# Kernel tuning notes

Hardware: AMD Instinct MI355X
Metric: run time of the kernel (lower is better)

The kernel has to match this reference:

```python
"""Two layers of a bidirectional hybrid encoder trunk with parallel gated token mixers.

Each layer (sandwich RMSNorm + adaLN conditioning on every sub-layer):
  1. half-step SwiGLU FFN (macaron, residual weight 1/2)
  2. parallel token mixing: one combined input projection whose columns are
     partitioned into four mixers plus four per-channel branch gates:
       A  multi-head latent attention (low-rank q / kv, decoupled rotary key)
       B  Conformer convolution module (GLU -> depthwise conv 31 -> LayerNorm -> swish -> pointwise)
       C  multi-scale centred mean pooling (windows 2/4/8/16) minus identity, per-group linear, per-channel scale
       D  FNet: real part of the 2-D DFT over (positions, group channels), then a linear map
     each branch is mapped to D_MODEL, merged by sigmoid gates, then one output projection
  3. half-step SwiGLU FFN (macaron, residual weight 1/2)

Inputs: x (BATCH, SEQ, D_MODEL) f32, c (BATCH, D_MODEL) f32, stacked per-layer weights.
Output: (BATCH, SEQ, D_MODEL).
"""
import jax, jax.numpy as jnp
from jax import lax

D_MODEL = 1024
BATCH = 4
SEQ = 8192
DEPTH = 2

D_FF = 2816
FFN_HALF = 0.5
N_HEADS = 8
Q_LORA = 352
KV_LORA = 128
QK_NOPE = 64
QK_ROPE = 32
V_HEAD = 64
ROPE_THETA = 10000.0
Q_BLOCK = 128
CONV_CH = 256
CONV_WIDTH = 31
POOL_WINDOWS = (2, 4, 8, 16)
POOL_GROUPS = 4
POOL_GC = 128
FNET_GROUPS = 4
FNET_GC = 128
N_BRANCH = 4
W_A = Q_LORA + KV_LORA + QK_ROPE
W_B = 2 * CONV_CH
W_C = POOL_GROUPS * POOL_GC
W_D = FNET_GROUPS * FNET_GC
W_MIX = W_A + W_B + W_C + W_D
W_IN = W_MIX + N_BRANCH * D_MODEL
N_SUB = 3
N_MOD = 3 * N_SUB
EPS = 1e-6


def rmsnorm(x, g):
    x32 = x.astype(jnp.float32)
    y = x32 * lax.rsqrt(jnp.mean(x32 * x32, axis=-1, keepdims=True) + EPS)
    return (y * g.astype(jnp.float32)).astype(x.dtype)


def layernorm(x, g, b):
    x32 = x.astype(jnp.float32)
    mu = jnp.mean(x32, axis=-1, keepdims=True)
    xc = x32 - mu
    y = xc * lax.rsqrt(jnp.mean(xc * xc, axis=-1, keepdims=True) + EPS)
    return (y * g.astype(jnp.float32) + b.astype(jnp.float32)).astype(x.dtype)


def modulate(h, shift, scale):
    return h * (1 + scale[:, None, :]) + shift[:, None, :]


def swiglu(h, w_in, w_out):
    gu = h @ w_in
    g, u = jnp.split(gu, 2, axis=-1)
    return (jax.nn.silu(g) * u) @ w_out


def rope_tables(seq, dim):
    pos = jnp.arange(seq, dtype=jnp.float32)
    inv = ROPE_THETA ** (-jnp.arange(0, dim, 2, dtype=jnp.float32) / dim)
    ang = pos[:, None] * inv[None, :]
    return jnp.cos(ang), jnp.sin(ang)


def apply_rope(x, cos, sin):
    x1, x2 = jnp.split(x, 2, axis=-1)
    c = cos.astype(x.dtype)
    s = sin.astype(x.dtype)
    return jnp.concatenate([x1 * c - x2 * s, x1 * s + x2 * c], axis=-1)


def dense_attention(q, k, v):
    B, S, H, Dq = q.shape
    nb = S // Q_BLOCK
    qb = q.reshape(B, nb, Q_BLOCK, H, Dq).transpose(1, 0, 2, 3, 4)
    sm_scale = Dq ** -0.5

    def one_block(qblk):
        s = jnp.einsum('bqhd,bkhd->bhqk', qblk, k).astype(jnp.float32) * sm_scale
        p = jax.nn.softmax(s, axis=-1).astype(v.dtype)
        return jnp.einsum('bhqk,bkhd->bqhd', p, v)

    o = lax.map(one_block, qb)
    return o.transpose(1, 0, 2, 3, 4).reshape(B, S, H, v.shape[-1])


def mla_mixer(za, q_norm_g, w_uq, kv_norm_g, w_ukv, w_a):
    B, S, _ = za.shape
    cq = za[..., :Q_LORA]
    ckv = za[..., Q_LORA:Q_LORA + KV_LORA]
    kr = za[..., Q_LORA + KV_LORA:]
    cos, sin = rope_tables(S, QK_ROPE)
    q = (rmsnorm(cq, q_norm_g) @ w_uq).reshape(B, S, N_HEADS, QK_NOPE + QK_ROPE)
    q_nope, q_rope = q[..., :QK_NOPE], q[..., QK_NOPE:]
    q_rope = apply_rope(q_rope, cos[:, None, :], sin[:, None, :])
    kv = (rmsnorm(ckv, kv_norm_g) @ w_ukv).reshape(B, S, N_HEADS, QK_NOPE + V_HEAD)
    k_nope, v = kv[..., :QK_NOPE], kv[..., QK_NOPE:]
    k_rope = apply_rope(kr, cos, sin)
    k_rope = jnp.broadcast_to(k_rope[:, :, None, :], (B, S, N_HEADS, QK_ROPE))
    qf = jnp.concatenate([q_nope, q_rope], axis=-1)
    kf = jnp.concatenate([k_nope, k_rope], axis=-1)
    o = dense_attention(qf, kf, v).reshape(B, S, N_HEADS * V_HEAD)
    return o @ w_a


def conv_mixer(zb, conv_w, conv_b, ln_g, ln_b, w_b):
    a, gt = jnp.split(zb, 2, axis=-1)
    u = a * jax.nn.sigmoid(gt)
    pad = CONV_WIDTH // 2
    y = lax.conv_general_dilated(
        u, conv_w[:, None, :].astype(u.dtype), window_strides=(1,), padding=[(pad, pad)],
        dimension_numbers=('NWC', 'WIO', 'NWC'), feature_group_count=CONV_CH) + conv_b
    y = jax.nn.silu(layernorm(y, ln_g, ln_b))
    return y @ w_b


def pool_mixer(zc, pool_w, pool_scale, w_c):
    B, S, _ = zc.shape
    ug = zc.reshape(B, S, POOL_GROUPS, POOL_GC)
    cs = jnp.cumsum(ug.astype(jnp.float32), axis=1)
    cs = jnp.pad(cs, ((0, 0), (1, 0), (0, 0), (0, 0)))
    t = jnp.arange(S)
    means = []
    for g, w in enumerate(POOL_WINDOWS):
        lo = w // 2
        hi = w - 1 - lo
        start = jnp.clip(t - lo, 0, S)
        end = jnp.clip(t + hi + 1, 0, S)
        win = cs[:, end, g] - cs[:, start, g]
        cnt = (end - start).astype(jnp.float32)[None, :, None]
        means.append(win / cnt)
    mean = jnp.stack(means, axis=2)
    d = (mean - ug.astype(jnp.float32)).astype(zc.dtype)
    y = jnp.einsum('bsgc,gcd->bsgd', d, pool_w).reshape(B, S, W_C) * pool_scale
    return y @ w_c


def fourier_mixer(zd, w_d):
    B, S, _ = zd.shape
    v = zd.astype(jnp.float32).reshape(B, S, FNET_GROUPS, FNET_GC)
    f = jnp.fft.fft2(v, axes=(1, 3), norm='ortho').real
    return f.astype(zd.dtype).reshape(B, S, W_D) @ w_d


def token_mixer(h, w_in, q_norm_g, w_uq, kv_norm_g, w_ukv, w_a, conv_w, conv_b,
                conv_ln_g, conv_ln_b, w_b, pool_w, pool_scale, w_c, w_d, w_out):
    B, S, D = h.shape
    z = h @ w_in
    za = z[..., :W_A]
    zb = z[..., W_A:W_A + W_B]
    zc = z[..., W_A + W_B:W_A + W_B + W_C]
    zd = z[..., W_A + W_B + W_C:W_MIX]
    gates = jax.nn.sigmoid(z[..., W_MIX:]).reshape(B, S, N_BRANCH, D)
    y_a = mla_mixer(za, q_norm_g, w_uq, kv_norm_g, w_ukv, w_a)
    y_b = conv_mixer(zb, conv_w, conv_b, conv_ln_g, conv_ln_b, w_b)
    y_c = pool_mixer(zc, pool_w, pool_scale, w_c)
    y_d = fourier_mixer(zd, w_d)
    merged = (gates[:, :, 0] * y_a + gates[:, :, 1] * y_b
              + gates[:, :, 2] * y_c + gates[:, :, 3] * y_d)
    return merged @ w_out


def setup_inputs(seed: int = 0) -> dict:
    key = jax.random.key(seed)
    ks = jax.random.split(key, 32)
    f32 = jnp.float32
    L, D = DEPTH, D_MODEL

    def nrm(k, shape, scale):
        return jax.random.normal(k, shape, f32) * scale

    return {
        "x": nrm(ks[0], (BATCH, SEQ, D), 1.0),
        "c": nrm(ks[1], (BATCH, D), 1.0),
        "ada_w": nrm(ks[2], (L, D, N_MOD * D), 0.5 * D ** -0.5),
        "ada_b": nrm(ks[3], (L, N_MOD * D), 0.02),
        "norm_g": 1.0 + nrm(ks[4], (L, 2 * N_SUB, D), 0.02),
        "ffn1_w_in": nrm(ks[5], (L, D, 2 * D_FF), D ** -0.5),
        "ffn1_w_out": nrm(ks[6], (L, D_FF, D), D_FF ** -0.5),
        "ffn2_w_in": nrm(ks[7], (L, D, 2 * D_FF), D ** -0.5),
        "ffn2_w_out": nrm(ks[8], (L, D_FF, D), D_FF ** -0.5),
        "w_in": nrm(ks[9], (L, D, W_IN), D ** -0.5),
        "q_norm_g": 1.0 + nrm(ks[10], (L, Q_LORA), 0.02),
        "w_uq": nrm(ks[11], (L, Q_LORA, N_HEADS * (QK_NOPE + QK_ROPE)), Q_LORA ** -0.5),
        "kv_norm_g": 1.0 + nrm(ks[12], (L, KV_LORA), 0.02),
        "w_ukv": nrm(ks[13], (L, KV_LORA, N_HEADS * (QK_NOPE + V_HEAD)), KV_LORA ** -0.5),
        "w_a": nrm(ks[14], (L, N_HEADS * V_HEAD, D), (N_HEADS * V_HEAD) ** -0.5),
        "conv_w": nrm(ks[15], (L, CONV_WIDTH, CONV_CH), CONV_WIDTH ** -0.5),
        "conv_b": nrm(ks[16], (L, CONV_CH), 0.02),
        "conv_ln_g": 1.0 + nrm(ks[17], (L, CONV_CH), 0.02),
        "conv_ln_b": nrm(ks[18], (L, CONV_CH), 0.02),
        "w_b": nrm(ks[19], (L, CONV_CH, D), CONV_CH ** -0.5),
        "pool_w": nrm(ks[20], (L, POOL_GROUPS, POOL_GC, POOL_GC), POOL_GC ** -0.5),
        "pool_scale": 1.0 + nrm(ks[21], (L, W_C), 0.1),
        "w_c": nrm(ks[22], (L, W_C, D), W_C ** -0.5),
        "w_d": nrm(ks[23], (L, W_D, D), W_D ** -0.5),
        "w_out": nrm(ks[24], (L, D, D), D ** -0.5),
    }


def reference(x, c, ada_w, ada_b, norm_g, ffn1_w_in, ffn1_w_out, ffn2_w_in, ffn2_w_out,
              w_in, q_norm_g, w_uq, kv_norm_g, w_ukv, w_a, conv_w, conv_b, conv_ln_g,
              conv_ln_b, w_b, pool_w, pool_scale, w_c, w_d, w_out):
    B = x.shape[0]
    c_act = jax.nn.silu(c)
    for l in range(DEPTH):
        mod = (c_act @ ada_w[l] + ada_b[l]).reshape(B, N_MOD, D_MODEL)
        h = modulate(rmsnorm(x, norm_g[l, 0]), mod[:, 0], mod[:, 1])
        y = rmsnorm(swiglu(h, ffn1_w_in[l], ffn1_w_out[l]), norm_g[l, 1])
        x = x + FFN_HALF * mod[:, 2][:, None, :] * y
        h = modulate(rmsnorm(x, norm_g[l, 2]), mod[:, 3], mod[:, 4])
        y = token_mixer(h, w_in[l], q_norm_g[l], w_uq[l], kv_norm_g[l], w_ukv[l], w_a[l],
                        conv_w[l], conv_b[l], conv_ln_g[l], conv_ln_b[l], w_b[l],
                        pool_w[l], pool_scale[l], w_c[l], w_d[l], w_out[l])
        x = x + mod[:, 5][:, None, :] * rmsnorm(y, norm_g[l, 3])
        h = modulate(rmsnorm(x, norm_g[l, 4]), mod[:, 6], mod[:, 7])
        y = rmsnorm(swiglu(h, ffn2_w_in[l], ffn2_w_out[l]), norm_g[l, 5])
        x = x + FFN_HALF * mod[:, 8][:, None, :] * y
    return x
```

## Files before the change

kernel.hip:

```cpp
#include <hip/hip_runtime.h>
#include <hip/hip_cooperative_groups.h>
#include <cstdio>
#include <cstdint>
namespace cg = cooperative_groups;
#ifndef DBG_MASK
#define DBG_MASK 0
#endif
namespace pg8 {
#define PG8_LAS __attribute__((address_space(3)))
typedef unsigned short bf16_t;
typedef short bf16x8 __attribute__((ext_vector_type(8)));
typedef float f32x4 __attribute__((ext_vector_type(4)));
typedef unsigned u32x4 __attribute__((ext_vector_type(4)));
constexpr int BM = 256, BK = 64, HALF = 128, HTB = HALF * BK * 2  , STAGE_BYTES = 8 * HTB, NXCD = 8, WGM = 8;

__host__ __device__ __forceinline__ int lds_byte(int r, int c) { const int st = (r >> 4) * 2 + (c >> 5), rr = r & 15, cc = c & 31, ob = rr * 64 + cc * 2; return st * 1024 + (ob ^ (((ob >> 9) & 1) << 5)); }
__host__ __device__ __forceinline__ void stage_rc(int b, int& R, int& C) { const int st = b / 1024, sb = b % 1024, swz = sb ^ (((sb >> 9) & 1) << 5); R = (st >> 1) * 16 + swz / 64; C = (st & 1) * 32 + (swz % 64) / 2; }
__host__ __device__ __forceinline__ int perm32(int rho) { const int n = rho >> 4, i = rho & 15; return 8 * (i >> 2) + 4 * n + (i & 3); }

struct Unit { int pm, pn; };
struct Gemm { const bf16_t* A; const bf16_t* Bt; int M, N, K; };

struct StaticOrder {
    int nM, nN, nwg, G, c;
// ... 263 lines not shown
            PG8_LDB(B0, 0, 0); PG8_LDB(B1, 0, 1); PG8_SCHED; PG8_LDA(At, 0, 0); PG8_STAGE(PG8_SA(1, 1), a1 + hstep, voffA);
            PG8_WAIT_V(8); PG8_WAIT_L(0); PG8_BAR; PG8_MMA(0, 0, At, B0); PG8_MMA(0, 1, At, B1); PG8_BAR; PG8_SCHED;
            PG8_LDA(At, 0, 1); PG8_STAGE(PG8_SB(0, 0), b2, voffB); PG8_STAGE(PG8_SB(0, 1), b2 + hstep, voffB); PG8_STAGE(PG8_SA(0, 0), a2, voffA);
            PG8_WAIT_V(8); PG8_WAIT_L(0); PG8_BAR; PG8_MMA(1, 0, At, B0); PG8_MMA(1, 1, At, B1); PG8_BAR; PG8_SCHED;
            PG8_LDB(B0, 1, 0); PG8_LDB(B1, 1, 1); PG8_SCHED; PG8_LDA(At, 1, 0); PG8_STAGE(PG8_SA(0, 1), a2 + hstep, voffA);
            PG8_WAIT_V(8); PG8_WAIT_L(0); PG8_BAR; PG8_MMA(0, 0, At, B0); PG8_MMA(0, 1, At, B1); PG8_BAR; PG8_SCHED;
            PG8_LDA(At, 1, 1); PG8_STAGE(PG8_SB(1, 0), b3, voffB); PG8_STAGE(PG8_SB(1, 1), b3 + hstep, voffB); PG8_STAGE(PG8_SA(1, 0), a3, voffA);
            PG8_WAIT_V(8); PG8_WAIT_L(0); PG8_BAR; PG8_MMA(1, 0, At, B0); PG8_MMA(1, 1, At, B1); PG8_BAR; PG8_SCHED;
            } else {
            PG8_LDB(B0, 0, 0); PG8_SCHED; PG8_LDA(At, 0, 0); PG8_STAGE(PG8_SA(1, 1), a1 + hstep, voffA);
            PG8_WAIT_L(8); PG8_BAR; PG8_WAIT_L(0); PG8_MMA(0, 0, At, B0); PG8_BAR; PG8_SCHED;
            PG8_LDB(B1, 0, 1); PG8_STAGE(PG8_SB(0, 0), b2, voffB);
            PG8_BAR; PG8_WAIT_L(0); PG8_MMA(0, 1, At, B1); PG8_BAR;
            PG8_LDA(At, 0, 1); PG8_STAGE(PG8_SA(0, 0), a2, voffA);
            PG8_BAR; PG8_WAIT_L(0); PG8_MMA(1, 0, At, B0); PG8_BAR; PG8_SCHED;
            PG8_STAGE(PG8_SB(0, 1), b2 + hstep, voffB);
            PG8_WAIT_V(6); PG8_BAR; PG8_MMA(1, 1, At, B1); PG8_BAR;
            PG8_LDB(B0, 1, 0); PG8_SCHED; PG8_LDA(At, 1, 0); PG8_STAGE(PG8_SA(0, 1), a2 + hstep, voffA);
            PG8_WAIT_L(8); PG8_BAR; PG8_WAIT_L(0); PG8_MMA(0, 0, At, B0); PG8_BAR; PG8_SCHED;
            PG8_LDB(B1, 1, 1); PG8_STAGE(PG8_SB(1, 0), b3, voffB);
            PG8_BAR; PG8_WAIT_L(0); PG8_MMA(0, 1, At, B1); PG8_BAR;
            PG8_LDA(At, 1, 1); PG8_STAGE(PG8_SA(1, 0), a3, voffA);
            PG8_BAR; PG8_WAIT_L(0); PG8_MMA(1, 0, At, B0); PG8_BAR; PG8_SCHED;
            PG8_STAGE(PG8_SB(1, 1), b3 + hstep, voffB);
            PG8_WAIT_V(6); PG8_BAR; PG8_MMA(1, 1, At, B1); PG8_BAR;
            }
        }
        if constexpr (ALIGN_EPI) { if (wr == 0) PG8_BAR; }
        if constexpr (!Epi::AFTER_DRAIN) { E(acc, cur, wr, wc, fr, fq); S.done(cur); }
        if (!has_next) break;
#pragma unroll
        for (int a = 0; a < 2; ++a)
#pragma unroll
            for (int b = 0; b < 2; ++b)
#pragma unroll
                for (int m = 0; m < 4; ++m)
#pragma unroll
                    for (int n = 0; n < 2; ++n) acc[a][b][m][n] = (f32x4){0.f, 0.f, 0.f, 0.f};
        cur = nxt; cA = nA; cB = nB; ++ui;
        if constexpr (ALIGN_EPI) { if (wr == 1) PG8_BAR; }
    }
    PG8_WAIT_V(0);
    if constexpr (!ALIGN_EPI) { if (wr == 0) PG8_BAR; }
    PG8_BAR;
    if constexpr (Epi::AFTER_DRAIN) { E.fused(acc, cur, wr, wc, fr, fq, lds, wid, lane); S.done(cur); }
#undef PG8_SA
#undef PG8_SB
#undef PG8_STAGE
#undef PG8_LDA
#undef PG8_LDB
#undef PG8_MMA
#undef PG8_WAIT_V
#undef PG8_WAIT_L
#undef PG8_BAR
#undef PG8_SCHED
}
}

#define DI __device__ __forceinline__
#define LAS __attribute__((address_space(3)))
typedef unsigned short bf16;
typedef unsigned v4u __attribute__((ext_vector_type(4)));
typedef unsigned v2u __attribute__((ext_vector_type(2)));
typedef float f32x4 __attribute__((ext_vector_type(4)));
typedef float f32x16 __attribute__((ext_vector_type(16)));
typedef short bf16x8 __attribute__((ext_vector_type(8)));
typedef short s16x4 __attribute__((ext_vector_type(4)));
using pg8::pk2; using pg8::bflo; using pg8::bfhi; using pg8::sigm;

constexpr int NWAVES = 8, NTHR = 512;
constexpr int DM = 1024, BATCH = 4, SEQ = 8192, T = BATCH * SEQ, DEPTH = 2, DFF = 2816;
constexpr int QL = 352, QLP = 384, KVL = 128, WIN = 6144, NMOD = 9;
constexpr float EPS = 1e-6f;
constexpr float C2 = 0.10206207261596577f * 1.4426950408889634f;
constexpr int LDS_BYTES = 131072 + 1024;

constexpr size_t MiB = 1u << 20;
constexpr size_t WS_MOD = 0;
constexpr size_t WS_COS = 512 * 1024, WS_SIN = 1 * MiB;
constexpr size_t WS_TW = 1536 * 1024;
constexpr size_t WS_WDFTC = 1792 * 1024;
constexpr size_t WS_WFFTA = 2 * MiB;
constexpr size_t WS_W64 = 2 * MiB + 256 * 1024;
constexpr size_t WS_W = 4 * MiB;
constexpr size_t W_FFN_IN = 0, W_FFN_OUT = 11 * MiB, W_FFN_STRIDE = 16 * MiB + 512 * 1024;
constexpr size_t W_MIXIN = 33 * MiB;
constexpr size_t W_UQ = 45 * MiB;
constexpr size_t W_UKV = 45 * MiB + 640 * 1024;
constexpr size_t W_A = 46 * MiB, W_B = 47 * MiB, W_C = 47 * MiB + 512 * 1024, W_D = 48 * MiB + 512 * 1024, W_OUT = 49 * MiB + 512 * 1024;
constexpr size_t WS_H = 56 * MiB;
constexpr size_t WS_O = 120 * MiB, WS_YB = 152 * MiB, WS_DP = 168 * MiB, WS_F = 200 * MiB;
constexpr size_t WS_TMP = 232 * MiB;
constexpr size_t WS_ACT = WS_TMP, WS_Y = 408 * MiB;
constexpr size_t WS_ZA = 232 * MiB, WS_U = 264 * MiB, WS_ZC = 280 * MiB, WS_ZD = 312 * MiB, WS_CQN = 344 * MiB, WS_CKVN = 368 * MiB, WS_KR = 376 * MiB;
constexpr size_t WS_Q = 380 * MiB, WS_KN = 428 * MiB, WS_VT = 460 * MiB;
constexpr size_t WS_ZT = 232 * MiB, WS_YP = 296 * MiB, WS_GATES = 232 * MiB;
constexpr size_t WS_END = 512 * MiB;

struct Args { const float* in[25]; float* out; unsigned char* ws; };

struct Ctx { int tid, lane, wave, G, bid; LAS unsigned char* lds; };

DI float wave_sum(float v) {
#pragma unroll
    for (int o = 1; o < 64; o <<= 1) v += __shfl_xor(v, o);
    return v;
}
DI void sincos_turns(double turns, float& sn, float& cs) {
    const double r = turns - __builtin_rint(turns);
    const double x = r * 6.283185307179586476925287, x2 = x * x;
    double ts = x, tc = 1.0, s = x, c = 1.0;
#pragma unroll 1
    for (int k = 1; k <= 14; ++k) { tc = -tc * x2 / (double)((2 * k - 1) * (2 * k)); c += tc; ts = -ts * x2 / (double)((2 * k) * (2 * k + 1)); s += ts; }
    sn = (float)s; cs = (float)c;
}

DI void transpose_item(const float* W, int Kreal, int N, bf16* WT, int Kpad, int mode, LAS float* scr, int item, int lane) {
    const int nblk = N / 32, kb = item / nblk, nb = item % nblk, k0 = 64 * kb, n0 = 32 * nb;
#pragma unroll 8
    for (int i = 0; i < 32; ++i) { const int kk = 2 * i + (lane >> 5); scr[kk * 33 + (lane & 31)] = (k0 + kk < Kreal) ? W[(size_t)(k0 + kk) * N + n0 + (lane & 31)] : 0.f; }
    asm volatile("s_waitcnt lgkmcnt(0)" ::: "memory");
    int r0;
    if (mode == 1) { const int half = N / 2; const int j = n0 >= half ? n0 - half : n0; r0 = (j >> 7) * 256 + (n0 >= half ? 128 : 0) + (j & 127); }
    else if (mode == 2) { if (n0 >= 512 && n0 < 1024) { const int j = (n0 - 512) & 255, gt = (n0 - 512) >> 8; r0 = 512 + (j >> 7) * 256 + gt * 128 + (j & 127); } else r0 = n0; }
    else if (mode == 3) { const int hd = n0 >> 7, c = n0 & 127; r0 = (c >= 64 ? 512 : 0) + hd * 64 + (c & 63); }
    else r0 = n0;
    const int c = lane & 7;
#pragma unroll
    for (int j = 0; j < 4; ++j) { const int n = (lane >> 3) + 8 * j; const LAS float* s = scr + (8 * c) * 33 + n;
        v4u o; o.x = pk2(s[0 * 33], s[1 * 33]); o.y = pk2(s[2 * 33], s[3 * 33]); o.z = pk2(s[4 * 33], s[5 * 33]); o.w = pk2(s[6 * 33], s[7 * 33]);
        *(v4u*)(WT + (size_t)(r0 + n) * Kpad + k0 + 8 * c) = o; }
    asm volatile("s_waitcnt lgkmcnt(0)" ::: "memory");
}

DI void convert_weights(const Ctx& F0, const Args& a, int l) {
    Ctx F = F0; asm volatile("" : "+v"(F.tid), "+v"(F.lane));
    LAS float* scr = (LAS float*)(F.lds + F.wave * 16384);
    bf16* Wb = (bf16*)(a.ws + WS_W);
    const int gw = F.bid * NWAVES + F.wave, NGW = F.G * NWAVES;
    constexpr int I_FI = 16 * 176, I_FO = 44 * 32, I_MI = 16 * 192, I_UQ = 6 * 24, I_UKV = 2 * 32, I_A = 8 * 32, I_B = 4 * 32, I_D = 8 * 32, I_O = 16 * 32;
    constexpr int NITEMS = 2 * I_FI + 2 * I_FO + I_MI + I_UQ + I_UKV + I_A + I_B + I_D + I_O;
    for (int it = gw; it < NITEMS; it += NGW) {
        int r = it;
        if (r < I_FI) { transpose_item(a.in[5] + (size_t)l * DM * 2 * DFF, DM, 2 * DFF, Wb + (W_FFN_IN) / 2, DM, 1, scr, r, F.lane); continue; } r -= I_FI;
        if (r < I_FI) { transpose_item(a.in[7] + (size_t)l * DM * 2 * DFF, DM, 2 * DFF, Wb + (W_FFN_STRIDE + W_FFN_IN) / 2, DM, 1, scr, r, F.lane); continue; } r -= I_FI;
        if (r < I_FO) { transpose_item(a.in[6] + (size_t)l * DFF * DM, DFF, DM, Wb + (W_FFN_OUT) / 2, DFF, 0, scr, r, F.lane); continue; } r -= I_FO;
        if (r < I_FO) { transpose_item(a.in[8] + (size_t)l * DFF * DM, DFF, DM, Wb + (W_FFN_STRIDE + W_FFN_OUT) / 2, DFF, 0, scr, r, F.lane); continue; } r -= I_FO;
        if (r < I_MI) { transpose_item(a.in[9] + (size_t)l * DM * WIN, DM, WIN, Wb + W_MIXIN / 2, DM, 2, scr, r, F.lane); continue; } r -= I_MI;
        if (r < I_UQ) { transpose_item(a.in[11] + (size_t)l * QL * 768, QL, 768, Wb + W_UQ / 2, QLP, 0, scr, r, F.lane); continue; } r -= I_UQ;
        if (r < I_UKV) { transpose_item(a.in[13] + (size_t)l * KVL * 1024, KVL, 1024, Wb + W_UKV / 2, KVL, 3, scr, r, F.lane); continue; } r -= I_UKV;
        if (r < I_A) { transpose_item(a.in[14] + (size_t)l * 512 * DM, 512, DM, Wb + W_A / 2, 512, 0, scr, r, F.lane); continue; } r -= I_A;
        if (r < I_B) { transpose_item(a.in[19] + (size_t)l * 256 * DM, 256, DM, Wb + W_B / 2, 256, 0, scr, r, F.lane); continue; } r -= I_B;
        if (r < I_D) { transpose_item(a.in[23] + (size_t)l * 512 * DM, 512, DM, Wb + W_D / 2, 512, 0, scr, r, F.lane); continue; } r -= I_D;
        transpose_item(a.in[24] + (size_t)l * DM * DM, DM, DM, Wb + W_OUT / 2, DM, 0, scr, r, F.lane);
    }
    const float* pw = a.in[20] + (size_t)l * 4 * 128 * 128; const float* ps = a.in[21] + (size_t)l * 512; const float* wc = a.in[22] + (size_t)l * 512 * DM;
    bf16* WcT = Wb + W_C / 2;
    for (int o = F.bid * NTHR + F.tid; o < 512 * DM; o += F.G * NTHR) {
        const int n = o & 1023, k = o >> 10, g = k >> 7;
        const float* pr = pw + (size_t)k * 128; const float* sc = ps + g * 128; const float* wr = wc + (size_t)(g * 128) * DM + n;
        float acc = 0.f;
#pragma unroll 4
        for (int d = 0; d < 128; ++d) acc += pr[d] * sc[d] * wr[(size_t)d * DM];
        WcT[(size_t)n * 512 + k] = (bf16)(pk2(acc, 0.f) & 0xffffu);
    }
}

DI void build_tables(const Ctx& F, const Args& a) {
    const int gt = F.bid * NTHR + F.tid, NT_ = F.G * NTHR;
    float* cosT = (float*)(a.ws + WS_COS); float* sinT = (float*)(a.ws + WS_SIN);
    for (int o = gt; o < SEQ * 16; o += NT_) { const int s = o >> 4, i = o & 15;
        const float inv = __builtin_amdgcn_exp2f(-(float)i * (13.287712379549449f / 16.0f));
        const float ang = (float)s * inv; float sn, cs; sincos_turns((double)ang * 0.15915494309189533577, sn, cs); cosT[o] = cs; sinT[o] = sn; }
    float* tw = (float*)(a.ws + WS_TW);
    for (int o = gt; o < 8192; o += NT_) { float sn, cs; sincos_turns((double)o / 8192.0, sn, cs); tw[2 * o] = cs; tw[2 * o + 1] = sn; }
    bf16* wdc = (bf16*)(a.ws + WS_WDFTC);
    for (int o = gt; o < 256 * 128; o += NT_) { const int m = o >> 7, c = o & 127, ri = m >> 7, kc = m & 127; float sn, cs; sincos_turns((double)((kc * c) & 127) / 128.0, sn, cs);
        const float v = (ri == 0 ? cs : -sn) * 0.08838834764831845f; wdc[o] = (bf16)(pk2(v, 0.f) & 0xffffu); }
    bf16* wfa = (bf16*)(a.ws + WS_WFFTA);
    for (int o = gt; o < 256 * 256; o += NT_) { const int m = o >> 8, k = o & 255, rp = m >> 7, k1 = m & 127, ri = k >> 7, s1 = k & 127; float sn, cs; sincos_turns((double)((k1 * s1) & 127) / 128.0, sn, cs);
        const float v = (rp == ri ? cs : (rp == 0 ? sn : -sn)) * 0.08838834764831845f; wfa[o] = (bf16)(pk2(v, 0.f) & 0xffffu); }
    bf16* w64 = (bf16*)(a.ws + WS_W64);
    for (int o = gt; o < 256 * 128; o += NT_) { const int m = o >> 7, k = o & 127, ri = k >> 6, s2 = k & 63; float sn, cs; sincos_turns((double)((m * s2) & 63) / 64.0, sn, cs);
        const float v = m < 64 ? (ri == 0 ? cs : sn) * 0.125f : 0.f; w64[o] = (bf16)(pk2(v, 0.f) & 0xffffu); }
// ... 167 lines not shown
#pragma unroll
        for (int i = 0; i < 16; ++i) { o0[i] = 0.f; o1[i] = 0.f; negm[i] = 0.f; }
        float lrun = 0.f;
#pragma unroll 1
        for (int t = 0; t < SEQ / 64; ++t) {
            const int cur = t & 1, nxt = cur ^ 1; const bool more = (t + 1 < SEQ / 64);
            if (more) { g0 = *(const v4u*)(kn_src + (size_t)(t + 1) * 64 * 64); g1 = *(const v4u*)(kr_src + (size_t)(t + 1) * 64 * 32); g2 = *(const v4u*)(v_src + (t + 1) * 64); }
            const LAS unsigned char* kb = lds + cur * AK_BUF + r * AK_ROW + h * 16;
            const LAS unsigned char* vb = lds + 2 * AK_BUF + cur * AV_BUF + r * AV_ROW + h * 8;
            f32x16 p0 = negm, p1 = negm;
#pragma unroll
            for (int d0 = 0; d0 < 6; ++d0) { const bf16x8 a0 = *(const LAS bf16x8*)(kb + d0 * 32), a1 = *(const LAS bf16x8*)(kb + 32 * AK_ROW + d0 * 32);
                p0 = __builtin_amdgcn_mfma_f32_32x32x16_bf16(a0, qr[d0], p0, 0, 0, 0); p1 = __builtin_amdgcn_mfma_f32_32x32x16_bf16(a1, qr[d0], p1, 0, 0, 0); }
            float mx = __builtin_fmaxf(__builtin_fmaxf(p0[0], p0[1]), p1[0]);
#pragma unroll
            for (int i = 2; i < 16; i += 2) mx = __builtin_fmaxf(__builtin_fmaxf(mx, p0[i]), p0[i + 1]);
#pragma unroll
            for (int i = 1; i < 15; i += 2) mx = __builtin_fmaxf(__builtin_fmaxf(mx, p1[i]), p1[i + 1]);
            mx = __builtin_fmaxf(mx, p1[15]);
            mx = __builtin_fmaxf(mx, __shfl_xor(mx, 32));
            if (t == 0 || __any(mx > 8.0f)) {
                const float dl = (t == 0) ? mx : __builtin_fmaxf(mx, 0.f), f = (t == 0) ? 1.0f : __builtin_amdgcn_exp2f(-dl);
#pragma unroll
                for (int i = 0; i < 16; ++i) { p0[i] -= dl; p1[i] -= dl; negm[i] -= dl; o0[i] *= f; o1[i] *= f; }
                lrun *= f;
            }
            float ps0 = 0.f, ps1 = 0.f;
#pragma unroll
            for (int i = 0; i < 16; ++i) { p0[i] = __builtin_amdgcn_exp2f(p0[i]); p1[i] = __builtin_amdgcn_exp2f(p1[i]); ps0 += p0[i]; ps1 += p1[i]; }
            lrun += ps0 + ps1;
#pragma unroll
            for (int st = 0; st < 4; ++st) {
                v4u pw;
                if (st == 0) { pw.x = pk2(p0[0], p0[1]); pw.y = pk2(p0[2], p0[3]); pw.z = pk2(p0[4], p0[5]); pw.w = pk2(p0[6], p0[7]); }
                else if (st == 1) { pw.x = pk2(p0[8], p0[9]); pw.y = pk2(p0[10], p0[11]); pw.z = pk2(p0[12], p0[13]); pw.w = pk2(p0[14], p0[15]); }
                else if (st == 2) { pw.x = pk2(p1[0], p1[1]); pw.y = pk2(p1[2], p1[3]); pw.z = pk2(p1[4], p1[5]); pw.w = pk2(p1[6], p1[7]); }
                else { pw.x = pk2(p1[8], p1[9]); pw.y = pk2(p1[10], p1[11]); pw.z = pk2(p1[12], p1[13]); pw.w = pk2(p1[14], p1[15]); }
                const bf16x8 pb = __builtin_bit_cast(bf16x8, pw);
                const v2u va0 = *(const LAS v2u*)(vb + st * 32), va1 = *(const LAS v2u*)(vb + st * 32 + 16);
                const v2u vc0 = *(const LAS v2u*)(vb + 32 * AV_ROW + st * 32), vc1 = *(const LAS v2u*)(vb + 32 * AV_ROW + st * 32 + 16);
                const bf16x8 fa = __builtin_bit_cast(bf16x8, (v4u){va0.x, va0.y, va1.x, va1.y}), fc = __builtin_bit_cast(bf16x8, (v4u){vc0.x, vc0.y, vc1.x, vc1.y});
                o0 = __builtin_amdgcn_mfma_f32_32x32x16_bf16(fa, pb, o0, 0, 0, 0); o1 = __builtin_amdgcn_mfma_f32_32x32x16_bf16(fc, pb, o1, 0, 0, 0);
            }
            if (more) { *(LAS v4u*)(lds + nxt * AK_BUF + kn_dst) = g0; if (tid < 256) *(LAS v4u*)(lds + nxt * AK_BUF + kr_dst) = g1;
                *(LAS v2u*)(lds + nxt * AV_BUF + v_dst) = (v2u){g2.x, g2.y}; *(LAS v2u*)(lds + nxt * AV_BUF + v_dst + 8) = (v2u){g2.z, g2.w}; }
            __syncthreads();
        }
        const float ltot = lrun + __shfl_xor(lrun, 32), inv = 1.0f / ltot;
        bf16* Op = O + ((size_t)b * SEQ + qb * 256 + wid * 32 + r) * 512 + hd * 64 + 4 * h;
#pragma unroll
        for (int g = 0; g < 4; ++g) {
            v2u w0, w1; w0.x = pk2(o0[4 * g] * inv, o0[4 * g + 1] * inv); w0.y = pk2(o0[4 * g + 2] * inv, o0[4 * g + 3] * inv);
            w1.x = pk2(o1[4 * g] * inv, o1[4 * g + 1] * inv); w1.y = pk2(o1[4 * g + 2] * inv, o1[4 * g + 3] * inv);
            *(v2u*)(Op + 8 * g) = w0; *(v2u*)(Op + 32 + 8 * g) = w1; }
    }
}

template <class Epi> DI void run_gemm(const Ctx& F, const bf16* A, const bf16* Bt, int M, int N, int K, const Epi& E) {
    int Kv = K; asm volatile("" : "+s"(Kv)); pg8::Gemm g{A, Bt, M, N, Kv}; pg8::StaticOrder S; S.init(M, N, F.G, F.bid);
    pg8::gemm_phase<Epi, pg8::StaticOrder, true, true>((PG8_LAS unsigned char*)F.lds, g, S, E);
}

#if defined(__HIP_DEVICE_COMPILE__)
typedef const __attribute__((address_space(4))) Args* ArgsP;
DI Args load_args(ArgsP p) { asm volatile("" : "+s"(p)); Args r; const __attribute__((address_space(4))) unsigned long long* q = (const __attribute__((address_space(4))) unsigned long long*)p; unsigned long long* d = (unsigned long long*)&r;
#pragma unroll
    for (int i = 0; i < (int)(sizeof(Args) / 8); ++i) d[i] = q[i];
    return r; }
#define KERNARG_PTR() ((ArgsP)__builtin_amdgcn_kernarg_segment_ptr())
#else
typedef const Args* ArgsP;
__host__ __device__ static inline Args load_args(ArgsP p) { return *p; }
#define KERNARG_PTR() ((ArgsP)nullptr)
#endif
#define LOADARGS() const Args a = load_args(ap0); unsigned char* const ws = a.ws; bf16* const Wb = (bf16*)(ws + WS_W); bf16* const H = (bf16*)(ws + WS_H); bf16* const ACT = (bf16*)(ws + WS_ACT); bf16* const Y = (bf16*)(ws + WS_Y); float* const X = a.out; \
    const float* const mod = (const float*)(ws + WS_MOD); const float* const ng = a.in[4] + (size_t)l * 6 * DM; const float* const modl = mod + (size_t)l * 4 * NMOD * DM; (void)Wb; (void)H; (void)ACT; (void)Y; (void)X; (void)ng; (void)modl;

#define GSYNC() do { asm volatile("s_waitcnt vmcnt(0) lgkmcnt(0)" ::: "memory"); grid.sync(); __builtin_amdgcn_fence(__ATOMIC_ACQUIRE, "agent"); asm volatile("s_waitcnt vmcnt(0)" ::: "memory"); } while (0)
__global__ void __launch_bounds__(NTHR, 2) fwd_megakernel(Args a_unused) {
    extern __shared__ __attribute__((aligned(16))) unsigned char lds_raw[];
    cg::grid_group grid = cg::this_grid();
    Ctx F; F.tid = threadIdx.x; F.lane = F.tid & 63; F.wave = __builtin_amdgcn_readfirstlane(F.tid >> 6); F.G = gridDim.x; F.bid = blockIdx.x; F.lds = (LAS unsigned char*)lds_raw;
    const ArgsP ap0 = KERNARG_PTR();

    { const int l = 0; LOADARGS();
      build_tables(F, a);
      compute_mod(F, a);
      convert_weights(F, a, 0); }
    GSYNC();
    { const int l = 0; LOADARGS();
      rowwise(F, a.in[0], nullptr, 0.f, nullptr, nullptr, X, a.in[4], mod + 0 * DM, mod + 1 * DM, H, false, true); }
    GSYNC();

#pragma unroll 1
    for (int l = 0; l < DEPTH; ++l) {
#pragma unroll 1
        for (int half = 0; half < 2; ++half) {
            { LOADARGS(); pg8::EpiSwiglu E{ACT, DFF}; run_gemm(F, H, Wb + (half * W_FFN_STRIDE + W_FFN_IN) / 2, T, 2 * DFF, DM, E); }
            GSYNC();
            { LOADARGS(); pg8::EpiPlain E{Y, DM}; run_gemm(F, ACT, Wb + (half * W_FFN_STRIDE + W_FFN_OUT) / 2, T, DM, DFF, E); }
            GSYNC();
            { LOADARGS();
              if (half == 0) rowwise(F, X, Y, 0.5f, modl + 2 * DM, ng + 1 * DM, X, ng + 2 * DM, modl + 3 * DM, modl + 4 * DM, H, true, true);
              else {
                const bool nxt = (l + 1 < DEPTH);
                rowwise(F, X, Y, 0.5f, modl + 8 * DM, ng + 5 * DM, X, ng + 6 * DM, modl + 4 * NMOD * DM, modl + 4 * NMOD * DM + DM, H, true, nxt);
                if (nxt) convert_weights(F, a, l + 1);
              } }
            GSYNC();
            if (half == 0) {
                { LOADARGS(); pg8::EpiMixA E{(bf16*)(ws + WS_ZA), (bf16*)(ws + WS_U), (bf16*)(ws + WS_ZC), (bf16*)(ws + WS_ZD)}; run_gemm(F, H, Wb + W_MIXIN / 2, T, 2048, DM, E); }
                GSYNC();
                { LOADARGS(); mixer_pre(F, a, l); }
                GSYNC();
                { LOADARGS(); pg8::EpiDftC E{(bf16*)(ws + WS_ZT)}; run_gemm(F, (const bf16*)(ws + WS_WDFTC), (const bf16*)(ws + WS_ZD), 256, T * 4, 128, E); }
                { LOADARGS(); pg8::EpiQ E{(bf16*)(ws + WS_Q), (const float*)(ws + WS_COS), (const float*)(ws + WS_SIN), C2}; run_gemm(F, (const bf16*)(ws + WS_CQN), Wb + W_UQ / 2, T, 768, QLP, E); }
                { LOADARGS(); pg8::EpiK E{(bf16*)(ws + WS_KN)}; run_gemm(F, (const bf16*)(ws + WS_CKVN), Wb + W_UKV / 2, T, 512, KVL, E); }
                { LOADARGS(); pg8::EpiVt E{(bf16*)(ws + WS_VT)}; run_gemm(F, Wb + W_UKV / 2 + 512 * KVL, (const bf16*)(ws + WS_CKVN), 512, T, KVL, E); }
                GSYNC();
                { LOADARGS(); pg8::EpiFftA E{(bf16*)(ws + WS_YP), (const pg8::f32x2_t*)(ws + WS_TW)}; run_gemm(F, (const bf16*)(ws + WS_WFFTA), (const bf16*)(ws + WS_ZT), 256, T * 4, 256, E); }
                { LOADARGS(); attn_phase(F, (const bf16*)(ws + WS_Q), (const bf16*)(ws + WS_KN), (const bf16*)(ws + WS_KR), (const bf16*)(ws + WS_VT), (bf16*)(ws + WS_O)); }
                GSYNC();
                { LOADARGS(); pg8::EpiFftC E{(bf16*)(ws + WS_F)}; run_gemm(F, (const bf16*)(ws + WS_W64), (const bf16*)(ws + WS_YP), 256, T * 8, 128, E); }
                GSYNC();
                { LOADARGS(); pg8::EpiSigm E{(bf16*)(ws + WS_GATES), 4096}; run_gemm(F, H, Wb + W_MIXIN / 2 + (size_t)2048 * DM, T, 4096, DM, E); }
                GSYNC();
#pragma unroll 1
                for (int br = 0; br < 4; ++br) { LOADARGS();
                    const bf16* A = br == 0 ? (const bf16*)(ws + WS_O) : br == 1 ? (const bf16*)(ws + WS_YB) : br == 2 ? (const bf16*)(ws + WS_DP) : (const bf16*)(ws + WS_F);
                    const bf16* B = br == 0 ? Wb + W_A / 2 : br == 1 ? Wb + W_B / 2 : br == 2 ? Wb + W_C / 2 : Wb + W_D / 2;
                    pg8::EpiMerge E{H, (const bf16*)(ws + WS_GATES), br}; run_gemm(F, A, B, T, DM, br == 1 ? 256 : 512, E);
                }
                GSYNC();
                { LOADARGS(); pg8::EpiPlain E{Y, DM}; run_gemm(F, H, Wb + W_OUT / 2, T, DM, DM, E); }
                GSYNC();
                { LOADARGS(); rowwise(F, X, Y, 1.0f, modl + 5 * DM, ng + 3 * DM, X, ng + 4 * DM, modl + 6 * DM, modl + 7 * DM, H, true, true); }
                GSYNC();
            }
        }
    }
}

extern "C" void kernel_launch(void* const* d_in, const int* in_sizes, int n_in, void* d_out, int out_size, void* d_ws, size_t ws_size, hipStream_t stream) {
    static int grid = 0;
    if (grid == 0) {
        int dev = 0, cus = 0, per_cu = 0;
        hipGetDevice(&dev); hipDeviceGetAttribute(&cus, hipDeviceAttributeMultiprocessorCount, dev);
        hipFuncSetAttribute((const void*)fwd_megakernel, hipFuncAttributeMaxDynamicSharedMemorySize, LDS_BYTES);
        hipOccupancyMaxActiveBlocksPerMultiprocessor(&per_cu, (const void*)fwd_megakernel, NTHR, LDS_BYTES);
        (void)hipGetLastError();
        if (n_in != 25 || ws_size < WS_END || per_cu < 1) { fprintf(stderr, "kernel_launch: unexpected config n_in %d ws %zu per_cu %d\n", n_in, ws_size, per_cu); if (per_cu < 1) per_cu = 1; }
        grid = cus > 0 ? cus : 256;
    }
    Args a{};
    for (int i = 0; i < 25; ++i) a.in[i] = (const float*)d_in[i];
    a.out = (float*)d_out; a.ws = (unsigned char*)d_ws;
    void* args[] = {&a};
    hipError_t e = hipLaunchCooperativeKernel((const void*)fwd_megakernel, dim3(grid), dim3(NTHR), args, LDS_BYTES, stream);
    if (e != hipSuccess) fprintf(stderr, "cooperative launch failed: %s (grid %d)\n", hipGetErrorString(e), grid);
}
```

Before: 8.003 ms.

## Replace cooperative grid.sync with hierarchical per-XCD atomic barrier

Swaps most cooperative-groups grid syncs in the megakernel for a custom two-level barrier. Blocks first arrive on a per-XCD counter, and one leader per XCD then joins a top-level counter, so fewer blocks contend on a single global atomic. Block counts per XCD are discovered at runtime, a timeout escape is included, and the barrier area is zeroed with a memset before each launch. In exchange it adds a memset, hand-rolled memory-ordering fences, and deadlock or ordering risk if the XCD id read or the counts are wrong.

New measurement: 7.163 ms. -10.5%, faster.

```diff
diff --git a/kernel.hip b/kernel.hip
--- a/kernel.hip
+++ b/kernel.hip
@@ -369,6 +369,7 @@
 constexpr size_t WS_WDFTC = 1792 * 1024;
 constexpr size_t WS_WFFTA = 2 * MiB;
 constexpr size_t WS_W64 = 2 * MiB + 256 * 1024;
+constexpr size_t WS_BAR = 3 * MiB, BAR_ZERO_BYTES = 16384;
 constexpr size_t WS_W = 4 * MiB;
 constexpr size_t W_FFN_IN = 0, W_FFN_OUT = 11 * MiB, W_FFN_STRIDE = 16 * MiB + 512 * 1024;
 constexpr size_t W_MIXIN = 33 * MiB;
@@ -387,6 +388,76 @@
 struct Args { const float* in[25]; float* out; unsigned char* ws; };
 
 struct Ctx { int tid, lane, wave, G, bid; LAS unsigned char* lds; };
+
+
+#define GAS __attribute__((address_space(1)))
+#define XB_TMO      128
+#define XB_XCNT(j)  (256  + 64 * (j))
+#define XB_XSUB(j)  (1280 + 64 * (j))
+#define XB_XGEN(j)  (2304 + 64 * (j))
+#define XB_TOP      3328
+#define XB_TOPGEN   3392
+#define XCD_BAR_WORDS 3456
+#define XB_SPIN_CAP (1u << 18)
+
+__device__ __forceinline__ unsigned xb_ld(unsigned* p)              { return __hip_atomic_load(p, __ATOMIC_RELAXED, __HIP_MEMORY_SCOPE_AGENT); }
+__device__ __forceinline__ unsigned xb_add(unsigned* p, unsigned v) { return __hip_atomic_fetch_add(p, v, __ATOMIC_RELAXED, __HIP_MEMORY_SCOPE_AGENT); }
+__device__ __forceinline__ unsigned xb_xcc_id() { return (unsigned)__builtin_amdgcn_s_getreg((3 << 11) | 20) & 0xFu; }
+#define XB_SPIN(cond, bar) do { unsigned _sp = 0; while (cond) { __builtin_amdgcn_s_sleep(1); \
+    if ((++_sp & 255u) == 0u) { if (xb_ld(&(bar)[XB_TMO])) break; if (_sp > XB_SPIN_CAP) { atomicAdd(&(bar)[XB_TMO], 1u); break; } } } } while (0)
+
+struct XcdBarrier {
+    unsigned* bar; unsigned x;
+    volatile LAS unsigned* st;
+};
+
+__device__ __forceinline__ XcdBarrier xcd_barrier_post(unsigned* bar, volatile LAS unsigned* st) {
+    XcdBarrier b; b.bar = bar; b.x = xb_xcc_id(); b.st = st;
+    if (threadIdx.x == 0) (void)xb_add(&bar[XB_XCNT(b.x)], 1u);
+    return b;
+}
+__device__ __forceinline__ void xcd_barrier_complete(unsigned* bar, unsigned x, unsigned& nloc, unsigned& nx) {
+    const unsigned G = gridDim.x * gridDim.y * gridDim.z;
+    unsigned sum, cnt, mine, sp = 0u;
+    for (;;) {
+        sum = 0u; cnt = 0u; mine = 0u;
+#pragma unroll
+        for (unsigned j = 0; j < 16; ++j) { const unsigned c = xb_ld(&bar[XB_XCNT(j)]); sum += c; cnt += (c > 0u) ? 1u : 0u; mine = (j == x) ? c : mine; }
+        if (sum == G) break;
+        __builtin_amdgcn_s_sleep(1);
+        if ((++sp & 255u) == 0u) { if (xb_ld(&bar[XB_TMO])) break; if (sp > XB_SPIN_CAP) { atomicAdd(&bar[XB_TMO], 1u); break; } }
+    }
+    nloc = mine > 0u ? mine : 1u; nx = cnt > 0u ? cnt : 1u;
+}
+
+__device__ __forceinline__ void xcd_barrier(const XcdBarrier& b) {
+    asm volatile("s_waitcnt vmcnt(0)" ::: "memory");
+    __syncthreads();
+    if (threadIdx.x == 0) {
+        unsigned* bar = b.bar;
+        __builtin_amdgcn_s_waitcnt(0);
+        unsigned nloc = b.st[0], nx = b.st[1];
+        if (nloc == 0u) { xcd_barrier_complete(bar, b.x, nloc, nx); b.st[0] = nloc; b.st[1] = nx; }
+        const unsigned old = xb_add(&bar[XB_XSUB(b.x)], 1u);
+        const unsigned gen = old / nloc;
+        if (old + 1u == (gen + 1u) * nloc) {
+            __builtin_amdgcn_fence(__ATOMIC_RELEASE, "agent");
+            asm volatile("s_waitcnt vmcnt(0)" ::: "memory");
+            const unsigned og = xb_add(&bar[XB_TOP], 1u);
+            const unsigned tg = og / nx;
+            if (og + 1u == (tg + 1u) * nx) xb_add(&bar[XB_TOPGEN], 1u);
+            else XB_SPIN(xb_ld(&bar[XB_TOPGEN]) == tg, bar);
+            __builtin_amdgcn_fence(__ATOMIC_ACQUIRE, "agent");
+            xb_add(&bar[XB_XGEN(b.x)], 1u);
+            asm volatile("s_waitcnt vmcnt(0)" ::: "memory");
+        } else {
+            XB_SPIN(xb_ld(&bar[XB_XGEN(b.x)]) == gen, bar);
+            __builtin_amdgcn_fence(__ATOMIC_ACQUIRE, "agent");
+            asm volatile("s_waitcnt vmcnt(0)" ::: "memory");
+        }
+    }
+    __syncthreads();
+}
 
 DI float wave_sum(float v) {
 #pragma unroll
@@ -720,6 +791,11 @@
     cg::grid_group grid = cg::this_grid();
     Ctx F; F.tid = threadIdx.x; F.lane = F.tid & 63; F.wave = __builtin_amdgcn_readfirstlane(F.tid >> 6); F.G = gridDim.x; F.bid = blockIdx.x; F.lds = (LAS unsigned char*)lds_raw;
     const ArgsP ap0 = KERNARG_PTR();
+    volatile LAS unsigned* bst = (volatile LAS unsigned*)(F.lds + 131072);
+    if (F.tid < 2) bst[F.tid] = 0u;
+    __syncthreads();
+    { const Args a0 = load_args(ap0); (void)xcd_barrier_post((unsigned*)(a0.ws + WS_BAR), bst); }
+#define XSYNC() do { const Args a_ = load_args(ap0); XcdBarrier xb_; xb_.bar = (unsigned*)(a_.ws + WS_BAR); xb_.x = xb_xcc_id(); xb_.st = (volatile LAS unsigned*)(F.lds + 131072); xcd_barrier(xb_); } while (0)
 
     { const int l = 0; LOADARGS();
       build_tables(F, a);
@@ -728,16 +804,16 @@
     GSYNC();
     { const int l = 0; LOADARGS();
       rowwise(F, a.in[0], nullptr, 0.f, nullptr, nullptr, X, a.in[4], mod + 0 * DM, mod + 1 * DM, H, false, true); }
-    GSYNC();
+    XSYNC();
 
 #pragma unroll 1
     for (int l = 0; l < DEPTH; ++l) {
 #pragma unroll 1
         for (int half = 0; half < 2; ++half) {
             { LOADARGS(); pg8::EpiSwiglu E{ACT, DFF}; run_gemm(F, H, Wb + (half * W_FFN_STRIDE + W_FFN_IN) / 2, T, 2 * DFF, DM, E); }
-            GSYNC();
+            XSYNC();
             { LOADARGS(); pg8::EpiPlain E{Y, DM}; run_gemm(F, ACT, Wb + (half * W_FFN_STRIDE + W_FFN_OUT) / 2, T, DM, DFF, E); }
-            GSYNC();
+            XSYNC();
             { LOADARGS();
               if (half == 0) rowwise(F, X, Y, 0.5f, modl + 2 * DM, ng + 1 * DM, X, ng + 2 * DM, modl + 3 * DM, modl + 4 * DM, H, true, true);
               else {
@@ -745,35 +821,35 @@
                 rowwise(F, X, Y, 0.5f, modl + 8 * DM, ng + 5 * DM, X, ng + 6 * DM, modl + 4 * NMOD * DM, modl + 4 * NMOD * DM + DM, H, true, nxt);
                 if (nxt) convert_weights(F, a, l + 1);
               } }
-            GSYNC();
+            XSYNC();
             if (half == 0) {
                 { LOADARGS(); pg8::EpiMixA E{(bf16*)(ws + WS_ZA), (bf16*)(ws + WS_U), (bf16*)(ws + WS_ZC), (bf16*)(ws + WS_ZD)}; run_gemm(F, H, Wb + W_MIXIN / 2, T, 2048, DM, E); }
-                GSYNC();
+                XSYNC();
                 { LOADARGS(); mixer_pre(F, a, l); }
-                GSYNC();
+                XSYNC();
                 { LOADARGS(); pg8::EpiDftC E{(bf16*)(ws + WS_ZT)}; run_gemm(F, (const bf16*)(ws + WS_WDFTC), (const bf16*)(ws + WS_ZD), 256, T * 4, 128, E); }
                 { LOADARGS(); pg8::EpiQ E{(bf16*)(ws + WS_Q), (const float*)(ws + WS_COS), (const float*)(ws + WS_SIN), C2}; run_gemm(F, (const bf16*)(ws + WS_CQN), Wb + W_UQ / 2, T, 768, QLP, E); }
                 { LOADARGS(); pg8::EpiK E{(bf16*)(ws + WS_KN)}; run_gemm(F, (const bf16*)(ws + WS_CKVN), Wb + W_UKV / 2, T, 512, KVL, E); }
                 { LOADARGS(); pg8::EpiVt E{(bf16*)(ws + WS_VT)}; run_gemm(F, Wb + W_UKV / 2 + 512 * KVL, (const bf16*)(ws + WS_CKVN), 512, T, KVL, E); }
-                GSYNC();
+                XSYNC();
                 { LOADARGS(); pg8::EpiFftA E{(bf16*)(ws + WS_YP), (const pg8::f32x2_t*)(ws + WS_TW)}; run_gemm(F, (const bf16*)(ws + WS_WFFTA), (const bf16*)(ws + WS_ZT), 256, T * 4, 256, E); }
                 { LOADARGS(); attn_phase(F, (const bf16*)(ws + WS_Q), (const bf16*)(ws + WS_KN), (const bf16*)(ws + WS_KR), (const bf16*)(ws + WS_VT), (bf16*)(ws + WS_O)); }
-                GSYNC();
+                XSYNC();
                 { LOADARGS(); pg8::EpiFftC E{(bf16*)(ws + WS_F)}; run_gemm(F, (const bf16*)(ws + WS_W64), (const bf16*)(ws + WS_YP), 256, T * 8, 128, E); }
-                GSYNC();
+                XSYNC();
                 { LOADARGS(); pg8::EpiSigm E{(bf16*)(ws + WS_GATES), 4096}; run_gemm(F, H, Wb + W_MIXIN / 2 + (size_t)2048 * DM, T, 4096, DM, E); }
-                GSYNC();
+                XSYNC();
 #pragma unroll 1
                 for (int br = 0; br < 4; ++br) { LOADARGS();
                     const bf16* A = br == 0 ? (const bf16*)(ws + WS_O) : br == 1 ? (const bf16*)(ws + WS_YB) : br == 2 ? (const bf16*)(ws + WS_DP) : (const bf16*)(ws + WS_F);
                     const bf16* B = br == 0 ? Wb + W_A / 2 : br == 1 ? Wb + W_B / 2 : br == 2 ? Wb + W_C / 2 : Wb + W_D / 2;
                     pg8::EpiMerge E{H, (const bf16*)(ws + WS_GATES), br}; run_gemm(F, A, B, T, DM, br == 1 ? 256 : 512, E);
                 }
-                GSYNC();
+                XSYNC();
                 { LOADARGS(); pg8::EpiPlain E{Y, DM}; run_gemm(F, H, Wb + W_OUT / 2, T, DM, DM, E); }
-                GSYNC();
+                XSYNC();
                 { LOADARGS(); rowwise(F, X, Y, 1.0f, modl + 5 * DM, ng + 3 * DM, X, ng + 4 * DM, modl + 6 * DM, modl + 7 * DM, H, true, true); }
-                GSYNC();
+                XSYNC();
             }
         }
     }
@@ -790,6 +866,7 @@
         if (n_in != 25 || ws_size < WS_END || per_cu < 1) { fprintf(stderr, "kernel_launch: unexpected config n_in %d ws %zu per_cu %d\n", n_in, ws_size, per_cu); if (per_cu < 1) per_cu = 1; }
         grid = cus > 0 ? cus : 256;
     }
+    (void)hipMemsetAsync((char*)d_ws + WS_BAR, 0, BAR_ZERO_BYTES, stream);
     Args a{};
     for (int i = 0; i < 25; ++i) a.in[i] = (const float*)d_in[i];
     a.out = (float*)d_out; a.ws = (unsigned char*)d_ws;
```
